# Performance work log

Measured on AMD Instinct MI355X. Metric: run time of the kernel, lower is better.

## Reference

```python
import math
import jax, jax.numpy as jnp
from jax import lax
import numpy as np

D_MODEL = 1024
BATCH = 2
SEQ = 8192
DEPTH = 2

HEAD_DIM = 64
MIX_WIDTH = D_MODEL
N_MIXERS = 4
HEADS_PER_MIXER = MIX_WIDTH // (N_MIXERS * HEAD_DIM)
GROUP_WIDTH = HEADS_PER_MIXER * HEAD_DIM
N_HEADS_TOTAL = N_MIXERS * HEADS_PER_MIXER
QUERY_BLOCK = 128
NUM_BUCKETS = 32
REL_MAX_DIST = 2048
DILATED_CONFIGS = ((128, 1), (512, 4), (2048, 16))
SWA_WINDOW = 128
SWA_KV_HEADS = HEADS_PER_MIXER // 2
DIFF_QK_DIM = HEAD_DIM // 2
CMP_LEN = 32
CMP_STRIDE = 16
CMP_HIDDEN = 256
SLC_BLOCK = 64
SLC_TOPK = 16
NSA_WINDOW = 512
NSA_BRANCHES = 3
RMS_EPS = 1e-6
NEG_INF = -1e30
FORCE_SELECT = 1e9
TINY = 1e-30
PROJ_SIZES = (
    GROUP_WIDTH, GROUP_WIDTH, GROUP_WIDTH,
    GROUP_WIDTH, SWA_KV_HEADS * HEAD_DIM, SWA_KV_HEADS * HEAD_DIM,
    GROUP_WIDTH, GROUP_WIDTH, GROUP_WIDTH,
    GROUP_WIDTH, HEAD_DIM, HEAD_DIM, HEAD_DIM, HEAD_DIM, HEAD_DIM, HEAD_DIM,
    HEADS_PER_MIXER * NSA_BRANCHES,
    MIX_WIDTH,
)
PROJ_WIDTH = sum(PROJ_SIZES)


def rms_norm(t, g):
    tf = t.astype(jnp.float32)
    y = tf * lax.rsqrt(jnp.mean(tf * tf, axis=-1, keepdims=True) + RMS_EPS) * g.astype(jnp.float32)
    return y.astype(t.dtype)


def t5_bucket(dist):
    n = jnp.maximum(dist, 0)
    max_exact = NUM_BUCKETS // 2
    nf = jnp.maximum(n, 1).astype(jnp.float32)
    large = max_exact + (jnp.log(nf / max_exact) / math.log(REL_MAX_DIST / max_exact)
                         * (NUM_BUCKETS - max_exact)).astype(jnp.int32)
    large = jnp.minimum(large, NUM_BUCKETS - 1)
    return jnp.where(n < max_exact, n, large)


def rel_bias(dist, table_h):
    return jnp.take(table_h, t5_bucket(dist), axis=0).astype(jnp.float32)


def masked_probs(s, valid, sink=None):
    s = jnp.where(valid, s, NEG_INF)
    m = jnp.max(s, axis=-1, keepdims=True)
    if sink is not None:
        m = jnp.maximum(m, sink)
    p = jnp.exp(s - m) * valid
    den = jnp.sum(p, axis=-1, keepdims=True)
    if sink is not None:
        den = den + jnp.exp(sink - m)
    return p, m, den


def banded_attention(q, k, v, table_h, max_dist, dist_scale=1, sink=None):
    bt, nh, seq_len, dh = q.shape
    n_prev = -(-max_dist // QUERY_BLOCK)
    nb = -(-seq_len // QUERY_BLOCK)
    pad = nb * QUERY_BLOCK - seq_len
    pad_seq = lambda t: jnp.pad(t, ((0, 0), (0, 0), (0, pad), (0, 0))).reshape(bt, nh, nb, QUERY_BLOCK, dh)
    qb = pad_seq(q)
    front = ((0, 0), (0, 0), (n_prev, 0), (0, 0), (0, 0))
    kbp = jnp.pad(pad_seq(k), front)
    vbp = jnp.pad(pad_seq(v), front)
    kk = jnp.concatenate([kbp[:, :, i:i + nb] for i in range(n_prev + 1)], axis=3)
    vv = jnp.concatenate([vbp[:, :, i:i + nb] for i in range(n_prev + 1)], axis=3)
    s = jnp.einsum('bhnqd,bhnkd->bhnqk', qb, kk).astype(jnp.float32) * (dh ** -0.5)
    qi = jnp.arange(QUERY_BLOCK)
    kj = jnp.arange((n_prev + 1) * QUERY_BLOCK) - n_prev * QUERY_BLOCK
    dist = qi[:, None] - kj[None, :]
    kpos = jnp.arange(nb)[:, None] * QUERY_BLOCK + kj[None, :]
    valid = ((dist >= 0) & (dist <= max_dist))[None] & (kpos >= 0)[:, None, :]
    s = s + rel_bias(dist * dist_scale, table_h).transpose(2, 0, 1)[:, None]
    if sink is not None:
        sink = sink.astype(jnp.float32).reshape(-1, 1, 1, 1)
    p, m, den = masked_probs(s, valid, sink)
    o = jnp.einsum('bhnqk,bhnkd->bhnqd', p, vv.astype(jnp.float32)) / den
    lse = (m + jnp.log(den))[..., 0]
    o = o.reshape(bt, nh, nb * QUERY_BLOCK, dh)[:, :, :seq_len]
    lse = lse.reshape(bt, nh, nb * QUERY_BLOCK)[:, :, :seq_len]
    return o.astype(q.dtype), lse


def dilated_attention(q, k, v, table_h):
    b, nh, s, dh = q.shape
    outs, lses = [], []
    for window, rate in DILATED_CONFIGS:
        fold = lambda t: t.reshape(b, nh, s // rate, rate, dh).transpose(0, 3, 1, 2, 4).reshape(b * rate, nh, s // rate, dh)
        o, lse = banded_attention(fold(q), fold(k), fold(v), table_h, window // rate, dist_scale=rate)
        outs.append(o.reshape(b, rate, nh, s // rate, dh).transpose(0, 2, 3, 1, 4).reshape(b, nh, s, dh).astype(jnp.float32))
        lses.append(lse.reshape(b, rate, nh, s // rate).transpose(0, 2, 3, 1).reshape(b, nh, s))
    wts = jax.nn.softmax(jnp.stack(lses, axis=0), axis=0)
    return jnp.sum(wts[..., None] * jnp.stack(outs, axis=0), axis=0).astype(q.dtype)


def diff_attention(q, k, v, lam, table_h):
    b, nh, s, _, dq = q.shape
    dv = v.shape[-1]
    kpos = jnp.arange(s)
    vf = v.astype(jnp.float32)
    lam = lam.astype(jnp.float32)

    def block(n):
        qb = lax.dynamic_slice_in_dim(q, n * QUERY_BLOCK, QUERY_BLOCK, axis=2)
        sc = jnp.einsum('bhqcd,bhkcd->bhcqk', qb, k).astype(jnp.float32) * (dq ** -0.5)
        qpos = n * QUERY_BLOCK + jnp.arange(QUERY_BLOCK)
        dist = qpos[:, None] - kpos[None, :]
        sc = sc + rel_bias(dist, table_h).transpose(2, 0, 1)[:, None]
        p, _, den = masked_probs(sc, dist >= 0)
        p = p / den
        a = p[:, :, 0] - lam * p[:, :, 1]
        return jnp.einsum('bhqk,bhkd->bhqd', a, vf)

    o = lax.map(block, jnp.arange(s // QUERY_BLOCK))
    return o.transpose(1, 2, 0, 3, 4).reshape(b, nh, s, dv)


def compress(t, pos, w1, b1, w2, b2):
    b, s, dh = t.shape
    chunks = t.reshape(b, s // CMP_STRIDE, CMP_STRIDE, dh)
    blocks = jnp.concatenate([chunks[:, :-1], chunks[:, 1:]], axis=2) + pos
    blocks = blocks.reshape(b, blocks.shape[1], CMP_LEN * dh)
    return jax.nn.gelu(blocks @ w1 + b1) @ w2 + b2


def nsa_attention(q, k_c, v_c, k_s, v_s, k_w, v_w, gates, cmp_pos, cmp_w1, cmp_b1, cmp_w2, cmp_b2, k_gains, table_h):
    b, nh, s, dh = q.shape
    scale = dh ** -0.5
    kc = rms_norm(compress(k_c, cmp_pos[0], cmp_w1[0], cmp_b1[0], cmp_w2[0], cmp_b2[0]), k_gains[0])
    vc = compress(v_c, cmp_pos[1], cmp_w1[1], cmp_b1[1], cmp_w2[1], cmp_b2[1]).astype(jnp.float32)
    n_cmp = kc.shape[1]
    cmp_end = jnp.arange(n_cmp) * CMP_STRIDE + CMP_LEN - 1
    n_blk = s // SLC_BLOCK
    n_sel = min(SLC_TOPK, n_blk)
    blk_ids = jnp.arange(n_blk)
    overlap = ((cmp_end[:, None] - CMP_LEN + 1 < (blk_ids[None, :] + 1) * SLC_BLOCK)
               & (cmp_end[:, None] >= blk_ids[None, :] * SLC_BLOCK)).astype(jnp.float32)
    ks_blocks = rms_norm(k_s, k_gains[1]).reshape(b, n_blk, SLC_BLOCK, dh)
    vs_blocks = v_s.reshape(b, n_blk, SLC_BLOCK, dh)
    b_idx = jnp.arange(b)[:, None, None]

    def chunk(n):
        qb = lax.dynamic_slice_in_dim(q, n * QUERY_BLOCK, QUERY_BLOCK, axis=2)
        qpos = n * QUERY_BLOCK + jnp.arange(QUERY_BLOCK)
        cdist = qpos[:, None] - cmp_end[None, :]
        sc = jnp.einsum('bhqd,bcd->bhqc', qb, kc).astype(jnp.float32) * scale
        sc = sc + rel_bias(cdist, table_h).transpose(2, 0, 1)
        p, _, den = masked_probs(sc, cdist >= 0)
        p = p / jnp.maximum(den, TINY)
        o_cmp = jnp.einsum('bhqc,bcd->bhqd', p, vc)
        imp = jnp.einsum('bhqc,cj->bqj', p, overlap)
        cur = qpos // SLC_BLOCK
        forced = (blk_ids == 0) | (blk_ids == cur[:, None]) | (blk_ids == cur[:, None] - 1)
        imp = jnp.where(forced, FORCE_SELECT, jnp.where(blk_ids <= cur[:, None], imp, NEG_INF))
        _, idx = lax.top_k(imp, n_sel)
        ks = ks_blocks[b_idx, idx].reshape(b, QUERY_BLOCK, n_sel * SLC_BLOCK, dh)
        vs = vs_blocks[b_idx, idx].reshape(b, QUERY_BLOCK, n_sel * SLC_BLOCK, dh)
        kpos = (idx[..., None] * SLC_BLOCK + jnp.arange(SLC_BLOCK)).reshape(b, QUERY_BLOCK, n_sel * SLC_BLOCK)
        sdist = qpos[None, :, None] - kpos
        ss = jnp.einsum('bhqd,bqkd->bhqk', qb, ks).astype(jnp.float32) * scale
        ss = ss + jnp.moveaxis(rel_bias(sdist, table_h), -1, 1)
        p2, _, den2 = masked_probs(ss, (sdist >= 0)[:, None])
        o_slc = jnp.einsum('bhqk,bqkd->bhqd', p2, vs.astype(jnp.float32)) / den2
        return o_cmp, o_slc

    o_cmp, o_slc = lax.map(chunk, jnp.arange(s // QUERY_BLOCK))
    unblock = lambda o: o.transpose(1, 2, 0, 3, 4).reshape(b, nh, s, dh)
    kw = jnp.repeat(rms_norm(k_w, k_gains[2])[:, None], nh, axis=1)
    vw = jnp.repeat(v_w[:, None], nh, axis=1)
    o_win, _ = banded_attention(q, kw, vw, table_h, NSA_WINDOW - 1)
    g = jax.nn.sigmoid(gates.astype(jnp.float32))
    o = g[..., 0:1] * unblock(o_cmp) + g[..., 1:2] * unblock(o_slc) + g[..., 2:3] * o_win.astype(jnp.float32)
    return o.astype(q.dtype)


def setup_inputs(seed: int = 0) -> dict:
    key = jax.random.key(seed)
    ks = jax.random.split(key, 15)
    nrm = lambda k, shape, sc: sc * jax.random.normal(k, shape, jnp.float32)
    return {
        'x': nrm(ks[0], (BATCH, SEQ, D_MODEL), 1.0),
        'rel_bias_table': nrm(ks[1], (NUM_BUCKETS, N_HEADS_TOTAL), 0.5),
        'norm_w': 1.0 + nrm(ks[2], (DEPTH, D_MODEL), 0.02),
        'w_in': nrm(ks[3], (DEPTH, D_MODEL, PROJ_WIDTH), D_MODEL ** -0.5),
        'w_out': nrm(ks[4], (DEPTH, MIX_WIDTH, D_MODEL), MIX_WIDTH ** -0.5),
        'qk_gain': 1.0 + nrm(ks[5], (DEPTH, 8, HEAD_DIM), 0.02),
        'qk_gain_diff': 1.0 + nrm(ks[6], (DEPTH, 2, DIFF_QK_DIM), 0.02),
        'attn_sinks': nrm(ks[7], (DEPTH, HEADS_PER_MIXER), 1.0),
        'diff_lambda': nrm(ks[8], (DEPTH, 4, DIFF_QK_DIM), 0.1),
        'diff_subln': 1.0 + nrm(ks[9], (DEPTH, HEAD_DIM), 0.02),
        'cmp_pos': nrm(ks[10], (DEPTH, 2, CMP_LEN, HEAD_DIM), 0.02),
        'cmp_w1': nrm(ks[11], (DEPTH, 2, CMP_LEN * HEAD_DIM, CMP_HIDDEN), (CMP_LEN * HEAD_DIM) ** -0.5),
        'cmp_b1': nrm(ks[12], (DEPTH, 2, CMP_HIDDEN), 0.02),
        'cmp_w2': nrm(ks[13], (DEPTH, 2, CMP_HIDDEN, HEAD_DIM), CMP_HIDDEN ** -0.5),
        'cmp_b2': nrm(ks[14], (DEPTH, 2, HEAD_DIM), 0.02),
    }


def reference(x, rel_bias_table, norm_w, w_in, w_out, qk_gain, qk_gain_diff, attn_sinks, diff_lambda,
              diff_subln, cmp_pos, cmp_w1, cmp_b1, cmp_w2, cmp_b2):
    b, s, _ = x.shape
    split_points = np.cumsum(PROJ_SIZES)[:-1]
    tables = [rel_bias_table[:, m * HEADS_PER_MIXER:(m + 1) * HEADS_PER_MIXER] for m in range(N_MIXERS)]
# ... rest of the reference not shown
```

## Files before the change

### kernel.hip

```cpp
#include <hip/hip_runtime.h>
#include <stdint.h>
#include <math.h>

typedef unsigned short bf16_t;
__device__ __forceinline__ float bf2f(bf16_t v) { return __uint_as_float((unsigned)v << 16); }
__device__ __forceinline__ bf16_t f2bf(float f) { unsigned u = __float_as_uint(f); return (bf16_t)((u + 0x7fffu + ((u >> 16) & 1u)) >> 16); }

constexpr int NB = 2, S = 8192, DM = 1024, MROWS = NB * S, PW = 3724, HP = 3840;
constexpr int C_AQ = 0, C_AK = 256, C_AV = 512, C_BQ = 768, C_BK = 1024, C_BV = 1152, C_CQ = 1280, C_CK = 1536, C_CV = 1792,
              C_DQ = 2048, C_KC = 2304, C_VC = 2368, C_KS = 2432, C_VS = 2496, C_KW = 2560, C_VW = 2624, C_GT = 2688, C_SILU = 2816;
constexpr float EPS = 1e-6f;
__device__ __forceinline__ int opq(int v) { asm volatile("" : "+v"(v)); return v; }

__device__ __forceinline__ int t5_bucket(int n) {
    if (n < 16) return n < 0 ? 0 : n;
    int b = 16;
    b += (n >= 22); b += (n >= 30); b += (n >= 40); b += (n >= 54); b += (n >= 73); b += (n >= 99); b += (n >= 134); b += (n >= 182);
    b += (n >= 246); b += (n >= 332); b += (n >= 450); b += (n >= 609); b += (n >= 825); b += (n >= 1117); b += (n >= 1513);
    return b;
}

template <int R>
__device__ __forceinline__ void k_rmsnorm(const int row0, const int stride, const int lane, const float* __restrict__ x, bf16_t* __restrict__ xn) {
    float4 v[R][4]; float ss[R];
// ... 314 lines not shown
#pragma unroll
        for (int ai = 0; ai < 2; ++ai)
#pragma unroll
            for (int m = 0; m < 4; ++m) {
                const int row = u.pm * BM + ai * HALF + wr * 64 + m * 16 + fr;
                const size_t off = (size_t)row * 1024 + col0;
                float ss = 0.f;
#pragma unroll
                for (int bj = 0; bj < 2; ++bj)
#pragma unroll
                    for (int n = 0; n < 2; ++n) {
                        if (first) {
                            const f32x4 b = *(const f32x4*)(xprev32 + off + bj * HALF + n * 16);
                            const f32x4 v = b + acc[ai][bj][m][n];
                            ss += (v[0] * v[0] + v[1] * v[1]) + (v[2] * v[2] + v[3] * v[3]);
                            uint2 o; o.x = cvt_pk_bf16(v[0], v[1]); o.y = cvt_pk_bf16(v[2], v[3]);
                            *(uint2*)(x1b + off + bj * HALF + n * 16) = o;
                        } else {
                            const uint2 r = *(const uint2*)(xprev16 + off + bj * HALF + n * 16);
                            const f32x4 b = (f32x4){__uint_as_float(r.x << 16), __uint_as_float(r.x & 0xffff0000u), __uint_as_float(r.y << 16), __uint_as_float(r.y & 0xffff0000u)};
                            *(f32x4*)(out + off + bj * HALF + n * 16) = b + acc[ai][bj][m][n];
                        }
                    }
                if (first) {
                    ss += __shfl_xor(ss, 16); ss += __shfl_xor(ss, 32);
                    if (fq == 0) exch[(ai * HALF + wr * 64 + m * 16 + fr) * 4 + wc] = ss;
                }
            }
        if (first) {
            asm volatile("s_waitcnt lgkmcnt(0)" ::: "memory"); __builtin_amdgcn_s_barrier(); asm volatile("" ::: "memory");
            if (wc == 0) {
                const int lane = fq * 16 + fr;
#pragma unroll
                for (int k = 0; k < 2; ++k) {
                    const int rl = k * HALF + wr * 64 + lane;
                    const f32x4 p = *(const PG8_LAS f32x4*)(exch + rl * 4);
                    const float tot = (p[0] + p[1]) + (p[2] + p[3]);
                    atomicAdd((unsigned long long*)rowss + (u.pm * BM + rl), (unsigned long long)(tot * 1048576.f + 0.5f));
                }
            }
        }
    }
};
}

template <int MODE>
__device__ __forceinline__ void p0_transpose_item(const float* __restrict__ W, bf16_t* __restrict__ WT, LAS float* scr, int item, int lane, int KR = 1024, int NC = 1024, const float* __restrict__ gk = nullptr) {
    const int NSRC = MODE == 0 ? 3724 : NC, NG = MODE == 0 ? 120 : NC / 32;
    const int kb = item / NG, nb = item % NG, k0 = 64 * kb, hc0 = 32 * nb;
    const int hc = hc0 + (lane & 31);
    int src = hc;
    if (MODE == 0) src = hc < 2700 ? hc : (hc < 2816 ? -1 : hc - 116);
    float wv[32];
#pragma unroll
    for (int i = 0; i < 32; ++i) { const int kk = 2 * i + (lane >> 5); wv[i] = src >= 0 ? W[(size_t)(k0 + kk) * NSRC + src] : 0.f; }
#pragma unroll
    for (int i = 0; i < 32; ++i) { const int kk = 2 * i + (lane >> 5); scr[kk * 33 + (lane & 31)] = MODE == 0 ? wv[i] * gk[k0 + kk] : wv[i]; }
    asm volatile("s_waitcnt lgkmcnt(0)" ::: "memory");
    const int c = lane & 7;
#pragma unroll
    for (int j = 0; j < 4; ++j) {
        const int n = (lane >> 3) + 8 * j; const LAS float* s = scr + (8 * c) * 33 + n;
        const int hcn = hc0 + n;
        int drow = hcn;
        if (MODE == 0) drow = (hcn & ~255) + ((hcn >> 5) & 1) * 128 + ((hcn >> 6) & 3) * 32 + (hcn & 31);
        uint4 o; o.x = (unsigned)f2bf(s[0]) | ((unsigned)f2bf(s[33]) << 16); o.y = (unsigned)f2bf(s[66]) | ((unsigned)f2bf(s[99]) << 16);
        o.z = (unsigned)f2bf(s[132]) | ((unsigned)f2bf(s[165]) << 16); o.w = (unsigned)f2bf(s[198]) | ((unsigned)f2bf(s[231]) << 16);
        if (MODE == 2) { const int k = k0 + 8 * c; *(uint4*)(WT + ((size_t)((((drow >> 5) * 8 + (k >> 8)) * 16 + ((k >> 4) & 15)) * 64 + ((k >> 3) & 1) * 32 + (drow & 31))) * 8) = o; }
        else *(uint4*)(WT + (size_t)drow * KR + k0 + 8 * c) = o;
    }
    asm volatile("s_waitcnt lgkmcnt(0)" ::: "memory");
}

namespace att {
typedef short bf16x8 __attribute__((ext_vector_type(8)));
typedef short v4i16 __attribute__((ext_vector_type(4)));
typedef float f32x16 __attribute__((ext_vector_type(16)));
typedef float f32x2_t __attribute__((ext_vector_type(2)));
typedef __bf16 bf16x2_t __attribute__((ext_vector_type(2)));
typedef unsigned u32x4 __attribute__((ext_vector_type(4)));
typedef float f32x4 __attribute__((ext_vector_type(4)));
__device__ __forceinline__ unsigned cvtpk(float lo, float hi) { f32x2_t v = {lo, hi}; bf16x2_t b = __builtin_convertvector(v, bf16x2_t); return __builtin_bit_cast(unsigned, b); }
__device__ __forceinline__ int crow(int r, int h) { return (r & 3) + 8 * (r >> 2) + 4 * h; }
constexpr float LOG2E = 1.4426950408889634f;
constexpr int L_KV = 0, KVB = 16384  , L_TAB = 32768  , L_WSCR = 83968  , L_IMP = 92160  , L_Q = 124928, L_SEL = 125184  , L_SB = 126464  ;

struct StageRegs { u32x4 k, v; };
__device__ __forceinline__ void stage_load(StageRegs& sr, const bf16_t* kp, const bf16_t* vp, bool valid, int ch) {
    sr.k = (u32x4){0u, 0u, 0u, 0u}; sr.v = sr.k;
    if (valid) { sr.k = *(const u32x4*)(kp + ch * 8); sr.v = *(const u32x4*)(vp + ch * 8); }
}
__device__ __forceinline__ void stage_write(LAS unsigned char* buf, const StageRegs& sr, int row, int ch) {
    *(LAS u32x4*)(buf + row * 128 + ((ch ^ (row & 7)) << 4)) = sr.k;
    *(LAS u32x4*)(buf + 8192 + (ch >> 2) * 4096 + row * 64 + (ch & 3) * 16) = sr.v;
}
__device__ __forceinline__ f32x16 load_tab16(const LAS float* tbl, int TSP, int jb) {
    const int sh = jb & 3; const LAS float* tp = tbl + sh * TSP + (jb - sh);
    const f32x4 t0 = *(const LAS f32x4*)(tp), t1 = *(const LAS f32x4*)(tp + 8), t2 = *(const LAS f32x4*)(tp + 16), t3 = *(const LAS f32x4*)(tp + 24);
    return (f32x16){t0[0], t0[1], t0[2], t0[3], t1[0], t1[1], t1[2], t1[3], t2[0], t2[1], t2[2], t2[3], t3[0], t3[1], t3[2], t3[3]};
}
__device__ __forceinline__ float exp_sum16(f32x16& acc) {
    float sa = 0.f, sb = 0.f;
#pragma unroll
    for (int r = 0; r < 16; r += 2) {
        acc[r] = __builtin_amdgcn_exp2f(acc[r]); acc[r + 1] = __builtin_amdgcn_exp2f(acc[r + 1]);
        sa += acc[r]; asm volatile("" : "+v"(sa)); sb += acc[r + 1]; asm volatile("" : "+v"(sb));
    }
    return sa + sb;
}
__device__ __forceinline__ f32x16 splat16(float v) { return (f32x16){v, v, v, v, v, v, v, v, v, v, v, v, v, v, v, v}; }
template <int S0, int S1>
__device__ __forceinline__ void qk_sub(f32x16& acc, const LAS unsigned char* buf, int sub, const bf16x8* qf, int lane) {
    const int key = 32 * sub + (lane & 31), h = lane >> 5;
    bf16x8 kf[S1 - S0];
#pragma unroll
    for (int s = S0; s < S1; ++s) kf[s - S0] = *(const LAS bf16x8*)(buf + key * 128 + (((2 * s + h) ^ (key & 7)) << 4));
    __builtin_amdgcn_sched_barrier(0);
#pragma unroll
    for (int s = S0; s < S1; ++s) acc = __builtin_amdgcn_mfma_f32_32x32x16_bf16(kf[s - S0], qf[s], acc, 0, 0, 0);
}
__device__ __forceinline__ void pack_p(const f32x16& p, bf16x8& pa0, bf16x8& pa1) {
    u32x4 w0, w1;
    w0.x = cvtpk(p[0], p[1]); w0.y = cvtpk(p[2], p[3]); w0.z = cvtpk(p[4], p[5]); w0.w = cvtpk(p[6], p[7]);
    w1.x = cvtpk(p[8], p[9]); w1.y = cvtpk(p[10], p[11]); w1.z = cvtpk(p[12], p[13]); w1.w = cvtpk(p[14], p[15]);
    pa0 = __builtin_bit_cast(bf16x8, w0); pa1 = __builtin_bit_cast(bf16x8, w1);
}
__device__ __forceinline__ void pv_sub(f32x16* o, const LAS unsigned char* buf, int sub, const bf16x8& pa0, const bf16x8& pa1, int lane) {
    const int h = lane >> 5, g16 = (lane >> 4) & 1, q4 = (lane & 15) >> 2, p4 = lane & 3;
    const LAS unsigned char* vb = buf + 8192 + (32 * sub + 4 * h + q4) * 64 + (16 * g16 + 4 * p4) * 2;
    bf16x8 vf[2][2];
#pragma unroll
    for (int dt = 0; dt < 2; ++dt) {
#pragma unroll
        for (int s2 = 0; s2 < 2; ++s2) {
            const v4i16 lo = __builtin_amdgcn_ds_read_tr16_b64_v4i16((LAS v4i16*)(vb + dt * 4096 + s2 * 1024));
            const v4i16 hi = __builtin_amdgcn_ds_read_tr16_b64_v4i16((LAS v4i16*)(vb + dt * 4096 + s2 * 1024 + 512));
            vf[dt][s2] = (bf16x8){lo[0], lo[1], lo[2], lo[3], hi[0], hi[1], hi[2], hi[3]};
        }
    }
    __builtin_amdgcn_sched_barrier(0);
    o[0] = __builtin_amdgcn_mfma_f32_32x32x16_bf16(pa0, vf[0][0], o[0], 0, 0, 0);
    o[1] = __builtin_amdgcn_mfma_f32_32x32x16_bf16(pa0, vf[1][0], o[1], 0, 0, 0);
    o[0] = __builtin_amdgcn_mfma_f32_32x32x16_bf16(pa1, vf[0][1], o[0], 0, 0, 0);
    o[1] = __builtin_amdgcn_mfma_f32_32x32x16_bf16(pa1, vf[1][1], o[1], 0, 0, 0);
}

__device__ __forceinline__ void pv_sub2(f32x16* oa, f32x16* ob, const LAS unsigned char* buf, int sub, const bf16x8& a0, const bf16x8& a1, const bf16x8& b0, const bf16x8& b1, int lane) {
    const int h = lane >> 5, g16 = (lane >> 4) & 1, q4 = (lane & 15) >> 2, p4 = lane & 3;
    const LAS unsigned char* vb = buf + 8192 + (32 * sub + 4 * h + q4) * 64 + (16 * g16 + 4 * p4) * 2;
#pragma unroll
    for (int dt = 0; dt < 2; ++dt) {
#pragma unroll
        for (int s2 = 0; s2 < 2; ++s2) {
            const v4i16 lo = __builtin_amdgcn_ds_read_tr16_b64_v4i16((LAS v4i16*)(vb + dt * 4096 + s2 * 1024));
            const v4i16 hi = __builtin_amdgcn_ds_read_tr16_b64_v4i16((LAS v4i16*)(vb + dt * 4096 + s2 * 1024 + 512));
            const bf16x8 vf = (bf16x8){lo[0], lo[1], lo[2], lo[3], hi[0], hi[1], hi[2], hi[3]};
            oa[dt] = __builtin_amdgcn_mfma_f32_32x32x16_bf16(s2 == 0 ? a0 : a1, vf, oa[dt], 0, 0, 0);
            ob[dt] = __builtin_amdgcn_mfma_f32_32x32x16_bf16(s2 == 0 ? b0 : b1, vf, ob[dt], 0, 0, 0);
        }
    }
}

struct BandArgs {
    const bf16_t* Hb;
    int cq, ck, cv;
    int rate, cls, f0, maxd;
// ... 269 lines not shown
        for (int ks = 0; ks < 16; ++ks) {
            const bf16x8 af = *(const LAS bf16x8*)(ab + 32 * ks);
            acc = __builtin_amdgcn_mfma_f32_32x32x16_bf16(af, bfr[ks], acc, 0, 0, 0);
        }
        CMP_AWRITE((ch + 1) & 1);
        __syncthreads();
    }
#undef CMP_ALOAD
#undef CMP_AWRITE
    {
        const int j = 32 * w + (lane & 31); const float bb = P.b1[j];
#pragma unroll
        for (int r = 0; r < 16; ++r) {
            const float x = acc[r] + bb;
            const float u = 0.7978845608028654f * (x + 0.044715f * x * x * x);
            const float th = 1.f - 2.f / (1.f + __expf(2.f * u));
            const float gl = 0.5f * x * (1.f + th);
            *(LAS bf16_t*)(hidl + crow(r, h) * 528 + j * 2) = f2bf(gl);
        }
    }
    __syncthreads();
    float outv[16]; float ssp[16];
    if (w < 2) {
        f32x16 a2 = (f32x16){};
        const bf16_t* w2p = P.W2T + (size_t)(32 * w + (lane & 31)) * 256 + 8 * h;
#pragma unroll
        for (int ks = 0; ks < 16; ++ks) {
            const bf16x8 af = *(const LAS bf16x8*)(hidl + (lane & 31) * 528 + (16 * ks + 8 * h) * 2);
            const bf16x8 bfr = *(const bf16x8*)(w2p + 16 * ks);
            a2 = __builtin_amdgcn_mfma_f32_32x32x16_bf16(af, bfr, a2, 0, 0, 0);
        }
        const float bb = P.b2[32 * w + (lane & 31)];
#pragma unroll
        for (int r = 0; r < 16; ++r) {
            outv[r] = a2[r] + bb;
            float ss = outv[r] * outv[r];
            ss += __shfl_xor(ss, 1); ss += __shfl_xor(ss, 2); ss += __shfl_xor(ss, 4); ss += __shfl_xor(ss, 8); ss += __shfl_xor(ss, 16);
            ssp[r] = ss;
            if ((lane & 31) == 0) ssx[w * 32 + crow(r, h)] = ss;
        }
    }
    __syncthreads();
    if (w < 2) {
        const int d = 32 * w + (lane & 31);
        const float gn = P.gain ? P.gain[d] : 1.f;
#pragma unroll
        for (int r = 0; r < 16; ++r) {
            const int row = 32 * P.rt + crow(r, h);
            float v = outv[r];
            if (P.gain) { const float tot = ssx[crow(r, h)] + ssx[32 + crow(r, h)]; v = v * rsqrtf(tot * (1.f / 64.f) + 1e-6f) * gn; }
            if (row <= 510) P.OUT[(size_t)row * 64 + d] = f2bf(v);
        }
    }
    __syncthreads();
}

struct NsaArgs {
    const bf16_t* Hb; size_t brow; int qb;
    const bf16_t* KC; const bf16_t* VC;
    const float* bias;
    const float* Mv;
    bf16_t* Y; unsigned* cdone;
    float* scr;
};
constexpr int GTOP = 2015, GTS = 2519, WTOP = 549, WTS = 588, DEAD = 4 * GTS + 4 * WTS;
__device__ __forceinline__ void nsa_unit(LAS unsigned char* lds, const NsaArgs& P) {
    const int tid = opq(threadIdx.x), lane = tid & 63, w = __builtin_amdgcn_readfirstlane(tid >> 6), hh = lane >> 5;
    const int n = lane & 31, q8 = n >> 2, hd = n & 3;
    LAS float* tg = (LAS float*)(lds + L_TAB);
    LAS float* tw = tg + 4 * GTS;
    LAS float* dead = tg + DEAD;
    LAS float* impw = (LAS float*)(lds + L_IMP) + w * 1024;
    LAS unsigned* selw = (LAS unsigned*)(lds + L_SEL) + w * 32;
    LAS unsigned* uni = (LAS unsigned*)(lds + L_SEL) + 256;
    LAS float* ws_ = (LAS float*)(lds + L_WSCR) + w * 256;
    LAS float* sbh = (LAS float*)(lds + L_SB);
    if (tid < 128) sbh[tid] = (P.bias[(tid & 31) * 16 + (tid >> 5)] - P.Mv[tid >> 5]) * LOG2E;
    __syncthreads();
    for (int e = tid; e < 4 * GTS; e += 512) { const int hq = e / GTS, j = e % GTS, dist = GTOP - j;
        tg[e] = dist >= 0 ? sbh[hq * 32 + t5_bucket(dist)] : -1e30f; }
    for (int e = tid; e < 4 * WTS; e += 512) { const int hq = e / WTS, j = e % WTS, dist = WTOP - j;
        tw[e] = (dist >= 0 && dist <= 511) ? sbh[hq * 32 + t5_bucket(dist)] : -1e30f; }
    if (tid < 64) dead[tid] = -1e30f;
    for (int e = lane; e < 1024; e += 64) impw[e] = 0.f;
    if (tid < 4) uni[tid] = 0u;
    const float cfar = sbh[hd * 32 + 31];
    const int tq = 64 * P.qb + 8 * w + q8;
    const int twmin = 64 * P.qb + 8 * w, twmax = twmin + 7;
    bf16x8 qf[4];
    {
        const bf16_t* qp = P.Hb + (size_t)tq * HP + C_DQ + 64 * hd + 8 * hh;
#pragma unroll
        for (int s = 0; s < 4; ++s) qf[s] = *(const bf16x8*)(qp + 16 * s);
        asm volatile("" : "+v"(qf[0]), "+v"(qf[1]), "+v"(qf[2]), "+v"(qf[3]));
    }
    {
        const bf16_t* gp = P.Hb + (size_t)tq * HP + C_GT + 3 * hd;
        if (hh == 0) { ws_[n] = bf2f(gp[0]); ws_[32 + n] = bf2f(gp[1]); ws_[64 + n] = bf2f(gp[2]); }
    }
    const int srow = tid >> 3, sch = tid & 7;
    StageRegs sr;
    f32x16 o[2], outv[2];
    float den = 0.f;
    o[0] = (f32x16){}; o[1] = (f32x16){};
    {
        const int kt0 = P.qb >= 8 ? P.qb - 8 : 0, nkt = P.qb - kt0 + 1;
        {
            const bf16_t* rp = P.Hb + (size_t)(64 * kt0 + srow) * HP;
            stage_load(sr, rp + C_KW, rp + C_VW, true, sch);
            stage_write(lds + L_KV, sr, srow, sch);
        }
        __syncthreads();
        for (int t = 0; t < nkt; ++t) {
            LAS unsigned char* buf = lds + L_KV + (t & 1) * KVB;
            if (t + 1 < nkt) { const bf16_t* rp = P.Hb + (size_t)(64 * (kt0 + t + 1) + srow) * HP; stage_load(sr, rp + C_KW, rp + C_VW, true, sch); }
#pragma unroll
            for (int sub = 0; sub < 2; ++sub) {
                const int kb = 64 * (kt0 + t) + 32 * sub;
                if (kb <= twmax && kb + 31 >= twmin - 511) {
                    f32x16 acc;
                    const LAS float* tb = tw + hd * WTS + (WTOP - (tq - kb - 4 * hh));
#pragma unroll
                    for (int r = 0; r < 16; ++r) acc[r] = tb[(r & 3) + 8 * (r >> 2)];
                    qk_sub<0, 4>(acc, buf, sub, qf, lane);
#pragma unroll
                    for (int r = 0; r < 1; ++r) den += exp_sum16(acc);
                    bf16x8 pa0, pa1; pack_p(acc, pa0, pa1);
                    pv_sub(o, buf, sub, pa0, pa1, lane);
                }
            }
            if (t + 1 < nkt) stage_write(lds + L_KV + ((t + 1) & 1) * KVB, sr, srow, sch);
            __syncthreads();
        }
    }
    {
        const float dt = den + __shfl_xor(den, 32);
        if (hh == 0) ws_[128 + n] = __builtin_amdgcn_rcpf(dt);
        asm volatile("s_waitcnt lgkmcnt(0)" ::: "memory");
#pragma unroll
        for (int r = 0; r < 16; ++r) { const int nn = crow(r, hh); const float gi = ws_[64 + nn] * ws_[128 + nn]; outv[0][r] = o[0][r] * gi; outv[1][r] = o[1][r] * gi; }
    }
    if (opq(threadIdx.x) == 128) {
        unsigned sp = 0;
        while (__hip_atomic_load(P.cdone, __ATOMIC_RELAXED, __HIP_MEMORY_SCOPE_AGENT) < 64u) { __builtin_amdgcn_s_sleep(2); if (++sp > (1u << 24)) break; }
        __builtin_amdgcn_fence(__ATOMIC_ACQUIRE, "agent"); asm volatile("s_waitcnt vmcnt(0)" ::: "memory");
    }
    __syncthreads();
    const int tlast = 64 * P.qb + 63;
    const int ntc = tlast >= 31 ? (((tlast - 31) >> 4) >> 6) + 1 : 0;
    float invden = 0.f; den = 0.f;
    o[0] = (f32x16){}; o[1] = (f32x16){};
    for (int pass = 0; pass < 2; ++pass) {
        if (ntc > 0) {
            __syncthreads();
            stage_load(sr, P.KC + (size_t)srow * 64, P.VC + (size_t)srow * 64, true, sch);
            stage_write(lds + L_KV, sr, srow, sch);
            __syncthreads();
            for (int t = 0; t < ntc; ++t) {
                LAS unsigned char* buf = lds + L_KV + (t & 1) * KVB;
                if (t + 1 < ntc) stage_load(sr, P.KC + (size_t)(64 * (t + 1) + srow) * 64, P.VC + (size_t)(64 * (t + 1) + srow) * 64, true, sch);
#pragma unroll
                for (int sub = 0; sub < 2; ++sub) {
                    const int cb = 64 * t + 32 * sub;
                    if (16 * cb + 31 <= twmax) {
                        f32x16 acc;
                        const int dmin = twmin - 16 * (cb + 31) - 31;
                        if (dmin >= 1513) acc = splat16(cfar);
                        else {
                            const LAS float* tb = tg + hd * GTS + (GTOP - (tq - 31 - 16 * cb - 64 * hh));
#pragma unroll
                            for (int r = 0; r < 16; ++r) acc[r] = tb[16 * ((r & 3) + 8 * (r >> 2))];
                        }
                        qk_sub<0, 4>(acc, buf, sub, qf, lane);
#pragma unroll
                        for (int r = 0; r < 16; ++r) acc[r] = __builtin_amdgcn_exp2f(acc[r]);
                        if (pass == 0) {
#pragma unroll
                            for (int r = 0; r < 16; ++r) { den += acc[r]; asm volatile("" : "+v"(den)); }
                        } else {
#pragma unroll
                            for (int r = 0; r < 16; ++r) acc[r] *= invden;
#pragma unroll
                            for (int g = 0; g < 4; ++g) {
                                float G = (acc[4 * g] + acc[4 * g + 1]) + (acc[4 * g + 2] + acc[4 * g + 3]), C = acc[4 * g + 3];
                                G += __shfl_xor(G, 1); G += __shfl_xor(G, 2); C += __shfl_xor(C, 1); C += __shfl_xor(C, 2);
                                if (hd == 0) {
                                    const int j = (cb >> 2) + 2 * g + hh;
                                    __hip_atomic_fetch_add(impw + q8 * 128 + j, G, __ATOMIC_RELAXED, __HIP_MEMORY_SCOPE_WORKGROUP);
                                    if (j + 1 < 128) __hip_atomic_fetch_add(impw + q8 * 128 + j + 1, C, __ATOMIC_RELAXED, __HIP_MEMORY_SCOPE_WORKGROUP);
                                }
                            }
                            bf16x8 pa0, pa1; pack_p(acc, pa0, pa1);
                            pv_sub(o, buf, sub, pa0, pa1, lane);
                        }
                    }
                }
                if (t + 1 < ntc) stage_write(lds + L_KV + ((t + 1) & 1) * KVB, sr, srow, sch);
                __syncthreads();
            }
        }
        if (pass == 0) { const float dt = den + __shfl_xor(den, 32); invden = dt > 0.f ? 1.f / dt : 0.f; }
    }
    asm volatile("s_waitcnt lgkmcnt(0)" ::: "memory");
#pragma unroll
    for (int r = 0; r < 16; ++r) { const float g0 = ws_[crow(r, hh)]; outv[0][r] += o[0][r] * g0; outv[1][r] += o[1][r] * g0; }
    {
        float* sp = P.scr + tid;
#pragma unroll
        for (int r = 0; r < 16; ++r) { sp[r * 512] = outv[0][r]; sp[(16 + r) * 512] = outv[1][r]; }
    }
    {
        const int qsel = lane >> 3, sb = lane & 7;
        unsigned key[16];
#pragma unroll
        for (int i4 = 0; i4 < 4; ++i4) {
            const f32x4 v = *(const LAS f32x4*)(impw + qsel * 128 + sb * 16 + 4 * i4);
#pragma unroll
            for (int e = 0; e < 4; ++e) {
                const int j = sb * 16 + 4 * i4 + e;
                const bool forced = (j == 0) | (j == P.qb) | (j == P.qb - 1);
                key[4 * i4 + e] = forced ? 0xFFFFFFFFu : (j <= P.qb ? __float_as_uint(v[e]) + 1u : 0u);
            }
        }
        unsigned T = 0u;
        for (int bit = 31; bit >= 0; --bit) {
            const unsigned cand = T | (1u << bit);
            int cnt = 0;
#pragma unroll
            for (int i = 0; i < 16; ++i) cnt += key[i] >= cand ? 1 : 0;
            cnt += __shfl_xor(cnt, 1); cnt += __shfl_xor(cnt, 2); cnt += __shfl_xor(cnt, 4);
            if (cnt >= 16) T = cand;
        }
        int cgt = 0, ceq = 0;
#pragma unroll
        for (int i = 0; i < 16; ++i) { cgt += key[i] > T ? 1 : 0; ceq += key[i] == T ? 1 : 0; }
        int cg = cgt; cg += __shfl_xor(cg, 1); cg += __shfl_xor(cg, 2); cg += __shfl_xor(cg, 4);
        int pre = 0;
#pragma unroll
        for (int k = 0; k < 8; ++k) { const int v = __shfl(ceq, (lane & ~7) + k); if (k < sb) pre += v; }
        int need = 16 - cg - pre;
        unsigned bits = 0u;
#pragma unroll
        for (int i = 0; i < 16; ++i) {
            const int j = sb * 16 + i;
            bool s_ = key[i] > T;
            if (key[i] == T) { if (need > 0) { s_ = true; } --need; }
            if (s_ && j <= P.qb) bits |= 1u << i;
        }
        const unsigned other = __shfl_xor(bits, 1);
        const unsigned word = (sb & 1) ? ((bits << 16) | other) : (bits | (other << 16));
        if ((sb & 1) == 0) { selw[qsel * 4 + (sb >> 1)] = word; __hip_atomic_fetch_or(uni + (sb >> 1), word, __ATOMIC_RELAXED, __HIP_MEMORY_SCOPE_WORKGROUP); }
    }
    __syncthreads();
    unsigned lm0 = selw[q8 * 4 + 0], lm1 = selw[q8 * 4 + 1], lm2 = selw[q8 * 4 + 2], lm3 = selw[q8 * 4 + 3];
    unsigned wm0 = 0, wm1 = 0, wm2 = 0, wm3 = 0;
#pragma unroll
    for (int k = 0; k < 8; ++k) { wm0 |= selw[k * 4 + 0]; wm1 |= selw[k * 4 + 1]; wm2 |= selw[k * 4 + 2]; wm3 |= selw[k * 4 + 3]; }
    wm0 = __builtin_amdgcn_readfirstlane(wm0); wm1 = __builtin_amdgcn_readfirstlane(wm1); wm2 = __builtin_amdgcn_readfirstlane(wm2); wm3 = __builtin_amdgcn_readfirstlane(wm3);
    const unsigned um0 = __builtin_amdgcn_readfirstlane(uni[0]), um1 = __builtin_amdgcn_readfirstlane(uni[1]), um2 = __builtin_amdgcn_readfirstlane(uni[2]), um3 = __builtin_amdgcn_readfirstlane(uni[3]);
#define NSA_WORD(a0, a1, a2, a3, j) ((j) < 32 ? (a0) : ((j) < 64 ? (a1) : ((j) < 96 ? (a2) : (a3))))
#define NSA_NEXT(j, res) do { int _j = (j); res = 128; while (_j < 128) { const unsigned _w = NSA_WORD(um0, um1, um2, um3, _j) >> (_j & 31); if (_w) { res = _j + __builtin_ctz(_w); break; } _j = (_j | 31) + 1; } } while (0)
    o[0] = (f32x16){}; o[1] = (f32x16){}; den = 0.f;
#define NSA_SLC_COMPUTE(JJ, BUF) do { \
        if ((NSA_WORD(wm0, wm1, wm2, wm3, (JJ)) >> ((JJ) & 31)) & 1u) { \
            const bool lsel = (NSA_WORD(lm0, lm1, lm2, lm3, (JJ)) >> ((JJ) & 31)) & 1u; \
            _Pragma("unroll") for (int sub = 0; sub < 2; ++sub) { \
                const int kb = 64 * (JJ) + 32 * sub; \
                if (kb <= twmax) { \
                    f32x16 acc; \
                    if (twmin - kb - 31 >= 1513) acc = splat16(lsel ? cfar : -1e30f); \
                    else { const LAS float* tb = lsel ? tg + hd * GTS + (GTOP - (tq - kb - 4 * hh)) : dead; \
                        _Pragma("unroll") for (int r = 0; r < 16; ++r) acc[r] = tb[(r & 3) + 8 * (r >> 2)]; } \
                    qk_sub<0, 4>(acc, (BUF), sub, qf, lane); \
                    den += exp_sum16(acc); \
                    bf16x8 pa0, pa1; pack_p(acc, pa0, pa1); \
                    pv_sub(o, (BUF), sub, pa0, pa1, lane); \
                } } } } while (0)
#define NSA_SLC_LOAD(JJ, SR) do { const bf16_t* rp_ = P.Hb + (size_t)(64 * (JJ) + srow) * HP; stage_load(SR, rp_ + C_KS, rp_ + C_VS, true, sch); } while (0)
    {
        LAS unsigned char* pb0 = lds + L_KV; LAS unsigned char* pb1 = lds + L_IMP;
        StageRegs a0, a1, b0, b1;
#define NSA_PAIR(prev, ra, rb) do { ra = 128; if ((prev) < 128) { NSA_NEXT((prev) + 1, ra); } rb = 128; if (ra < 128) { NSA_NEXT(ra + 1, rb); } } while (0)
#define NSA_SLC_LOADC(JJ, SR) do { const int jc_ = (JJ) < 128 ? (JJ) : 0; NSA_SLC_LOAD(jc_, SR); } while (0)
        int ca, cb_, n1a, n1b, n2a, n2b, n3a, n3b;
        NSA_NEXT(0, ca); cb_ = 128; if (ca < 128) { NSA_NEXT(ca + 1, cb_); }
        NSA_PAIR(cb_, n1a, n1b); NSA_PAIR(n1b, n2a, n2b);
        NSA_SLC_LOADC(ca, b0); NSA_SLC_LOADC(cb_, b1);
        NSA_SLC_LOADC(n1a, a0); NSA_SLC_LOADC(n1b, a1);
        stage_write(pb0, b0, srow, sch); stage_write(pb0 + KVB, b1, srow, sch);
        NSA_SLC_LOADC(n2a, b0); NSA_SLC_LOADC(n2b, b1);
        __syncthreads();
        for (;;) {
            NSA_SLC_COMPUTE(ca, pb0);
            if (cb_ < 128) NSA_SLC_COMPUTE(cb_, pb0 + KVB);
            stage_write(pb1, a0, srow, sch); stage_write(pb1 + KVB, a1, srow, sch);
            NSA_PAIR(n2b, n3a, n3b);
            NSA_SLC_LOADC(n3a, a0); NSA_SLC_LOADC(n3b, a1);
            __syncthreads();
            if (n1a >= 128) break;
            NSA_SLC_COMPUTE(n1a, pb1);
            if (n1b < 128) NSA_SLC_COMPUTE(n1b, pb1 + KVB);
            stage_write(pb0, b0, srow, sch); stage_write(pb0 + KVB, b1, srow, sch);
            int n4a, n4b; NSA_PAIR(n3b, n4a, n4b);
            NSA_SLC_LOADC(n4a, b0); NSA_SLC_LOADC(n4b, b1);
            __syncthreads();
            if (n2a >= 128) break;
            ca = n2a; cb_ = n2b; n1a = n3a; n1b = n3b; n2a = n4a; n2b = n4b;
        }
#undef NSA_PAIR
#undef NSA_SLC_LOADC
    }
#undef NSA_SLC_COMPUTE
#undef NSA_SLC_LOAD
    {
        const float dt = den + __shfl_xor(den, 32);
        if (hh == 0) ws_[96 + n] = 1.f / dt;
        asm volatile("s_waitcnt lgkmcnt(0)" ::: "memory");
        const float* sp = P.scr + tid;
#pragma unroll
// ... 284 lines not shown
```

Measured before the change: 1.128 ms.

## Split NSA compressed-branch denominator pass into K-only preloaded loop and use DPP reductions

The two-pass loop over compressed KV tiles is restructured. The denominator pass now preloads all K tiles (up to 8) into LDS at once, reusing the importance scratch region, and runs without the V staging and per-tile double-buffer syncs. The second pass then applies the reciprocal directly after exp2. Cross-lane shuffle reductions in the importance accumulation and top-k threshold search are replaced by DPP row operations, which avoid LDS-based permutes. The added cost is a larger up-front load and reuse of LDS that must be cleared afterwards. Correctness depends on ntc never exceeding 8 and on the DPP half-row mirror matching xor-4 semantics for a sum.

```diff
diff --git a/kernel.hip b/kernel.hip
--- a/kernel.hip
+++ b/kernel.hip
@@ -420,6 +420,9 @@
 typedef float f32x4 __attribute__((ext_vector_type(4)));
 __device__ __forceinline__ unsigned cvtpk(float lo, float hi) { f32x2_t v = {lo, hi}; bf16x2_t b = __builtin_convertvector(v, bf16x2_t); return __builtin_bit_cast(unsigned, b); }
 __device__ __forceinline__ int crow(int r, int h) { return (r & 3) + 8 * (r >> 2) + 4 * h; }
+template <int CTRL> __device__ __forceinline__ int dpp_i(int v) { return __builtin_amdgcn_update_dpp(0, v, CTRL, 0xF, 0xF, true); }
+template <int CTRL> __device__ __forceinline__ float dpp_f(float v) { return __int_as_float(dpp_i<CTRL>(__float_as_int(v))); }
+constexpr int DPP_XOR1 = 0xB1, DPP_XOR2 = 0x4E, DPP_HMIRROR = 0x141;
 constexpr float LOG2E = 1.4426950408889634f;
 constexpr int L_KV = 0, KVB = 16384  , L_TAB = 32768  , L_WSCR = 83968  , L_IMP = 92160  , L_Q = 124928, L_SEL = 125184  , L_SB = 126464  ;
 
@@ -855,7 +858,6 @@
     for (int e = tid; e < 4 * WTS; e += 512) { const int hq = e / WTS, j = e % WTS, dist = WTOP - j;
         tw[e] = (dist >= 0 && dist <= 511) ? sbh[hq * 32 + t5_bucket(dist)] : -1e30f; }
     if (tid < 64) dead[tid] = -1e30f;
-    for (int e = lane; e < 1024; e += 64) impw[e] = 0.f;
     if (tid < 4) uni[tid] = 0u;
     const float cfar = sbh[hd * 32 + 31];
     const int tq = 64 * P.qb + 8 * w + q8;
@@ -923,7 +925,38 @@
     const int ntc = tlast >= 31 ? (((tlast - 31) >> 4) >> 6) + 1 : 0;
     float invden = 0.f; den = 0.f;
     o[0] = (f32x16){}; o[1] = (f32x16){};
-    for (int pass = 0; pass < 2; ++pass) {
+    if (ntc > 0) {
+        u32x4 kreg[8];
+#pragma unroll
+        for (int t = 0; t < 8; ++t) { const int tt = t < ntc ? t : 0; kreg[t] = *(const u32x4*)(P.KC + (size_t)(64 * tt + srow) * 64 + sch * 8); }
+#pragma unroll
+        for (int t = 0; t < 8; ++t) *(LAS u32x4*)(lds + (t < 4 ? L_KV + t * 8192 : L_IMP + (t - 4) * 8192) + srow * 128 + ((sch ^ (srow & 7)) << 4)) = kreg[t];
+        __syncthreads();
+#pragma unroll 1
+        for (int t = 0; t < ntc; ++t) {
+            const LAS unsigned char* buf = lds + (t < 4 ? L_KV + t * 8192 : L_IMP + (t - 4) * 8192);
+#pragma unroll
+            for (int sub = 0; sub < 2; ++sub) {
+                const int cb = 64 * t + 32 * sub;
+                if (16 * cb + 31 <= twmax) {
+                    f32x16 acc;
+                    const int dmin = twmin - 16 * (cb + 31) - 31;
+                    if (dmin >= 1513) acc = splat16(cfar);
+                    else {
+                        const LAS float* tb = tg + hd * GTS + (GTOP - (tq - 31 - 16 * cb - 64 * hh));
+#pragma unroll
+                        for (int r = 0; r < 16; ++r) acc[r] = tb[16 * ((r & 3) + 8 * (r >> 2))];
+                    }
+                    qk_sub<0, 4>(acc, buf, sub, qf, lane);
+                    den += exp_sum16(acc);
+                }
+            }
+        }
+        __syncthreads();
+    }
+    { const float dt = den + __shfl_xor(den, 32); invden = dt > 0.f ? 1.f / dt : 0.f; }
+    for (int e = lane; e < 1024; e += 64) impw[e] = 0.f;
+    {
         if (ntc > 0) {
             __syncthreads();
             stage_load(sr, P.KC + (size_t)srow * 64, P.VC + (size_t)srow * 64, true, sch);
@@ -946,33 +979,25 @@
                         }
                         qk_sub<0, 4>(acc, buf, sub, qf, lane);
 #pragma unroll
-                        for (int r = 0; r < 16; ++r) acc[r] = __builtin_amdgcn_exp2f(acc[r]);
-                        if (pass == 0) {
-#pragma unroll
-                            for (int r = 0; r < 16; ++r) { den += acc[r]; asm volatile("" : "+v"(den)); }
-                        } else {
-#pragma unroll
-                            for (int r = 0; r < 16; ++r) acc[r] *= invden;
-#pragma unroll
-                            for (int g = 0; g < 4; ++g) {
-                                float G = (acc[4 * g] + acc[4 * g + 1]) + (acc[4 * g + 2] + acc[4 * g + 3]), C = acc[4 * g + 3];
-                                G += __shfl_xor(G, 1); G += __shfl_xor(G, 2); C += __shfl_xor(C, 1); C += __shfl_xor(C, 2);
-                                if (hd == 0) {
-                                    const int j = (cb >> 2) + 2 * g + hh;
-                                    __hip_atomic_fetch_add(impw + q8 * 128 + j, G, __ATOMIC_RELAXED, __HIP_MEMORY_SCOPE_WORKGROUP);
-                                    if (j + 1 < 128) __hip_atomic_fetch_add(impw + q8 * 128 + j + 1, C, __ATOMIC_RELAXED, __HIP_MEMORY_SCOPE_WORKGROUP);
-                                }
+                        for (int r = 0; r < 16; ++r) acc[r] = __builtin_amdgcn_exp2f(acc[r]) * invden;
+#pragma unroll
+                        for (int g = 0; g < 4; ++g) {
+                            float G = (acc[4 * g] + acc[4 * g + 1]) + (acc[4 * g + 2] + acc[4 * g + 3]), C = acc[4 * g + 3];
+                            G += dpp_f<DPP_XOR1>(G); G += dpp_f<DPP_XOR2>(G); C += dpp_f<DPP_XOR1>(C); C += dpp_f<DPP_XOR2>(C);
+                            if (hd == 0) {
+                                const int j = (cb >> 2) + 2 * g + hh;
+                                __hip_atomic_fetch_add(impw + q8 * 128 + j, G, __ATOMIC_RELAXED, __HIP_MEMORY_SCOPE_WORKGROUP);
+                                if (j + 1 < 128) __hip_atomic_fetch_add(impw + q8 * 128 + j + 1, C, __ATOMIC_RELAXED, __HIP_MEMORY_SCOPE_WORKGROUP);
                             }
-                            bf16x8 pa0, pa1; pack_p(acc, pa0, pa1);
-                            pv_sub(o, buf, sub, pa0, pa1, lane);
                         }
+                        bf16x8 pa0, pa1; pack_p(acc, pa0, pa1);
+                        pv_sub(o, buf, sub, pa0, pa1, lane);
                     }
                 }
                 if (t + 1 < ntc) stage_write(lds + L_KV + ((t + 1) & 1) * KVB, sr, srow, sch);
                 __syncthreads();
             }
         }
-        if (pass == 0) { const float dt = den + __shfl_xor(den, 32); invden = dt > 0.f ? 1.f / dt : 0.f; }
     }
     asm volatile("s_waitcnt lgkmcnt(0)" ::: "memory");
 #pragma unroll
@@ -1001,13 +1026,13 @@
             int cnt = 0;
 #pragma unroll
             for (int i = 0; i < 16; ++i) cnt += key[i] >= cand ? 1 : 0;
-            cnt += __shfl_xor(cnt, 1); cnt += __shfl_xor(cnt, 2); cnt += __shfl_xor(cnt, 4);
+            cnt += dpp_i<DPP_XOR1>(cnt); cnt += dpp_i<DPP_XOR2>(cnt); cnt += dpp_i<DPP_HMIRROR>(cnt);
             if (cnt >= 16) T = cand;
         }
         int cgt = 0, ceq = 0;
 #pragma unroll
         for (int i = 0; i < 16; ++i) { cgt += key[i] > T ? 1 : 0; ceq += key[i] == T ? 1 : 0; }
-        int cg = cgt; cg += __shfl_xor(cg, 1); cg += __shfl_xor(cg, 2); cg += __shfl_xor(cg, 4);
+        int cg = cgt; cg += dpp_i<DPP_XOR1>(cg); cg += dpp_i<DPP_XOR2>(cg); cg += dpp_i<DPP_HMIRROR>(cg);
         int pre = 0;
 #pragma unroll
         for (int k = 0; k < 8; ++k) { const int v = __shfl(ceq, (lane & ~7) + k); if (k < sb) pre += v; }
```

New measurement: 1.117 ms. Within noise of the previous version (-1.0%).
